# Kernel tuning notes

Hardware: AMD Instinct MI355X
Metric: run time of the kernel (lower is better)

The kernel has to match this reference:

```python
"""Hybrid bidirectional encoder block (one macaron layer + final RMSNorm).

Per layer (pre-RMSNorm everywhere, plain residual adds):
  x = x + 1/2 * SwiGLU_1(RMSNorm(x))
  h = RMSNorm(x); p = h @ W_in  (single combined projection, columns partitioned)
      MLA head group    : q-latent | kv-latent | shared decoupled rotary key
      dilated head group: q | k | v
  x = x + W_out( concat[ RMSNorm_g(MLA(p)), RMSNorm_g(DilatedSWA(p)) ] )
  x = x + 1/2 * SwiGLU_2(RMSNorm(x))
y = RMSNorm(x)

Input  x: (BATCH, SEQ, D_MODEL) float32.  Output: (BATCH, SEQ, D_MODEL).
All per-layer parameters carry a leading DEPTH axis.
"""
import jax, jax.numpy as jnp
from jax import lax
import numpy as np

D_MODEL = 1024
BATCH = 32
SEQ = 2048
DEPTH = 1

D_MIX = D_MODEL
HEAD_DIM = 64
N_MLA_HEADS = D_MIX // 2 // HEAD_DIM
N_DIL_HEADS = D_MIX // 2 // HEAD_DIM
MLA_NOPE_DIM = HEAD_DIM
MLA_ROPE_DIM = HEAD_DIM // 2
MLA_V_DIM = HEAD_DIM
MLA_Q_LORA = 3 * D_MODEL // 8
MLA_KV_LORA = D_MODEL // 4
D_MLA_OUT = N_MLA_HEADS * MLA_V_DIM
D_DIL_OUT = N_DIL_HEADS * HEAD_DIM
D_IN_PROJ = MLA_Q_LORA + MLA_KV_LORA + MLA_ROPE_DIM + 3 * D_DIL_OUT
IN_SPLITS = (MLA_Q_LORA, MLA_Q_LORA + MLA_KV_LORA, MLA_Q_LORA + MLA_KV_LORA + MLA_ROPE_DIM)
DIL_PAIRS = ((128, 1), (512, 4), (2048, 16))
PARTIAL_ROT_DIM = HEAD_DIM // 4
ROPE_THETA = 500000.0
D_FF = ((8 * D_MODEL // 3 + 255) // 256) * 256
Q_BLOCK = 128
NORM_EPS = 1e-6
MASK_VALUE = -1e30


def rms_norm(x, g):
    xf = x.astype(jnp.float32)
    y = xf * lax.rsqrt(jnp.mean(xf * xf, axis=-1, keepdims=True) + NORM_EPS)
    return (y * g.astype(jnp.float32)).astype(x.dtype)


def swiglu(x, w_gate, w_up, w_down):
    return (jax.nn.silu(x @ w_gate) * (x @ w_up)) @ w_down


def rope_tables(seq, rot_dim, dtype):
    half = rot_dim // 2
    inv_freq = ROPE_THETA ** (-jnp.arange(half, dtype=jnp.float32) * (2.0 / rot_dim))
    ang = jnp.arange(seq, dtype=jnp.float32)[:, None] * inv_freq[None, :]
    return jnp.cos(ang).astype(dtype), jnp.sin(ang).astype(dtype)


def apply_rope(x, cos, sin):
    half = cos.shape[-1]
    c = cos[:, None, :]
    s = sin[:, None, :]
    x1 = x[..., :half]
    x2 = x[..., half:2 * half]
    return jnp.concatenate([x1 * c - x2 * s, x2 * c + x1 * s, x[..., 2 * half:]], axis=-1)


def dense_attention(q, k, v):
    b, s, h, dk = q.shape
    nb = s // Q_BLOCK
    scale = dk ** -0.5
    qb = q.reshape(b, nb, Q_BLOCK, h, dk).transpose(1, 0, 2, 3, 4)

    def one_block(qblk):
        sc = jnp.einsum('bqhd,bkhd->bhqk', qblk, k, preferred_element_type=jnp.float32) * scale
        p = jax.nn.softmax(sc, axis=-1)
        return jnp.einsum('bhqk,bkhd->bqhd', p.astype(v.dtype), v)

    out = lax.map(one_block, qb)
    return out.transpose(1, 0, 2, 3, 4).reshape(b, s, h, v.shape[-1])


def banded_attention(q, k, v, half):
    L, dh = q.shape[-2], q.shape[-1]
    lead = q.shape[:-2]
    blk = min(Q_BLOCK, L)
    nb = -(-L // blk)
    lp = nb * blk
    span = blk + 2 * half
    pad_lead = [(0, 0)] * len(lead)
    qp = jnp.pad(q, pad_lead + [(0, lp - L), (0, 0)])
    kp = jnp.pad(k, pad_lead + [(half, lp - L + half), (0, 0)])
    vp = jnp.pad(v, pad_lead + [(half, lp - L + half), (0, 0)])
    idx = np.arange(nb)[:, None] * blk + np.arange(span)[None, :]
    kb = jnp.take(kp, idx, axis=-2)
    vb = jnp.take(vp, idx, axis=-2)
    qb = qp.reshape(*lead, nb, blk, dh)
    sc = jnp.einsum('...nqd,...nkd->...nqk', qb, kb, preferred_element_type=jnp.float32) * (dh ** -0.5)
    key_pos = idx - half
    t = np.arange(span)[None, :]
    qi = np.arange(blk)[:, None]
    band = (t >= qi) & (t <= qi + 2 * half)
    valid = (key_pos >= 0) & (key_pos < L)
    mask = band[None, :, :] & valid[:, None, :]
    sc = jnp.where(mask, sc, MASK_VALUE)
    m = jnp.max(sc, axis=-1, keepdims=True)
    p = jnp.exp(sc - m)
    denom = jnp.sum(p, axis=-1, keepdims=True)
    o = jnp.einsum('...nqk,...nkd->...nqd', (p / denom).astype(v.dtype), vb)
    lse = (m + jnp.log(denom))[..., 0]
    o = o.reshape(*lead, lp, dh)[..., :L, :]
    lse = lse.reshape(*lead, lp)[..., :L]
    return o, lse


def dilated_attention(q, k, v):
    b, s, h, dh = q.shape
    outs, lses = [], []
    for window, dil in DIL_PAIRS:
        L = s // dil

        def strided(t):
            return t.reshape(b, L, dil, h, dh).transpose(0, 2, 3, 1, 4)

        o, lse = banded_attention(strided(q), strided(k), strided(v), window // (2 * dil))
        outs.append(o.transpose(0, 3, 1, 2, 4).reshape(b, s, h, dh))
        lses.append(lse.transpose(0, 3, 1, 2).reshape(b, s, h))
    w = jax.nn.softmax(jnp.stack(lses, axis=0), axis=0)
    return jnp.einsum('nbsh,nbshd->bshd', w.astype(q.dtype), jnp.stack(outs, axis=0))


def _dense(key, fan_in, fan_out):
    return jax.random.normal(key, (DEPTH, fan_in, fan_out), jnp.float32) * fan_in ** -0.5


def _gain(key, dim):
    return 1.0 + 0.02 * jax.random.normal(key, (DEPTH, dim), jnp.float32)


def setup_inputs(seed: int = 0) -> dict:
    key = jax.random.key(seed)
    ks = jax.random.split(key, 20)
    return {
        "x": jax.random.normal(ks[0], (BATCH, SEQ, D_MODEL), jnp.float32),
        "ffn1_norm": _gain(ks[1], D_MODEL),
        "ffn1_w_gate": _dense(ks[2], D_MODEL, D_FF),
        "ffn1_w_up": _dense(ks[3], D_MODEL, D_FF),
        "ffn1_w_down": _dense(ks[4], D_FF, D_MODEL),
        "mix_norm": _gain(ks[5], D_MODEL),
        "w_in": _dense(ks[6], D_MODEL, D_IN_PROJ),
        "mla_q_norm": _gain(ks[7], MLA_Q_LORA),
        "mla_w_uq": _dense(ks[8], MLA_Q_LORA, N_MLA_HEADS * (MLA_NOPE_DIM + MLA_ROPE_DIM)),
        "mla_kv_norm": _gain(ks[9], MLA_KV_LORA),
        "mla_w_ukv": _dense(ks[10], MLA_KV_LORA, N_MLA_HEADS * (MLA_NOPE_DIM + MLA_V_DIM)),
        "mla_out_norm": _gain(ks[11], D_MLA_OUT),
        "dil_out_norm": _gain(ks[12], D_DIL_OUT),
        "w_out": _dense(ks[13], D_MIX, D_MODEL),
        "ffn2_norm": _gain(ks[14], D_MODEL),
        "ffn2_w_gate": _dense(ks[15], D_MODEL, D_FF),
        "ffn2_w_up": _dense(ks[16], D_MODEL, D_FF),
        "ffn2_w_down": _dense(ks[17], D_FF, D_MODEL),
        "final_norm": 1.0 + 0.02 * jax.random.normal(ks[18], (D_MODEL,), jnp.float32),
    }


def reference(x, ffn1_norm, ffn1_w_gate, ffn1_w_up, ffn1_w_down, mix_norm, w_in,
              mla_q_norm, mla_w_uq, mla_kv_norm, mla_w_ukv, mla_out_norm, dil_out_norm,
              w_out, ffn2_norm, ffn2_w_gate, ffn2_w_up, ffn2_w_down, final_norm):
    b, s, _ = x.shape
    cos_p, sin_p = rope_tables(s, PARTIAL_ROT_DIM, x.dtype)
    cos_m, sin_m = rope_tables(s, MLA_ROPE_DIM, x.dtype)
    for l in range(DEPTH):
        x = x + 0.5 * swiglu(rms_norm(x, ffn1_norm[l]), ffn1_w_gate[l], ffn1_w_up[l], ffn1_w_down[l])

        h = rms_norm(x, mix_norm[l])
        proj = h @ w_in[l]
        c_q, c_kv, k_rope, qkv_dil = jnp.split(proj, IN_SPLITS, axis=-1)

        q = (rms_norm(c_q, mla_q_norm[l]) @ mla_w_uq[l]).reshape(b, s, N_MLA_HEADS, MLA_NOPE_DIM + MLA_ROPE_DIM)
        q_mla = jnp.concatenate([q[..., :MLA_NOPE_DIM], apply_rope(q[..., MLA_NOPE_DIM:], cos_m, sin_m)], axis=-1)
        kv = (rms_norm(c_kv, mla_kv_norm[l]) @ mla_w_ukv[l]).reshape(b, s, N_MLA_HEADS, MLA_NOPE_DIM + MLA_V_DIM)
        k_nope = kv[..., :MLA_NOPE_DIM]
        v_mla = kv[..., MLA_NOPE_DIM:]
        k_r = apply_rope(k_rope[:, :, None, :], cos_m, sin_m)
        k_mla = jnp.concatenate([k_nope, jnp.broadcast_to(k_r, (b, s, N_MLA_HEADS, MLA_ROPE_DIM))], axis=-1)
        o_mla = dense_attention(q_mla, k_mla, v_mla).reshape(b, s, D_MLA_OUT)

        qkv = qkv_dil.reshape(b, s, 3, N_DIL_HEADS, HEAD_DIM)
        q_d = apply_rope(qkv[:, :, 0], cos_p, sin_p)
        k_d = apply_rope(qkv[:, :, 1], cos_p, sin_p)
        v_d = qkv[:, :, 2]
        o_dil = dilated_attention(q_d, k_d, v_d).reshape(b, s, D_DIL_OUT)

        mixed = jnp.concatenate([rms_norm(o_mla, mla_out_norm[l]), rms_norm(o_dil, dil_out_norm[l])], axis=-1)
        x = x + mixed @ w_out[l]

        x = x + 0.5 * swiglu(rms_norm(x, ffn2_norm[l]), ffn2_w_gate[l], ffn2_w_up[l], ffn2_w_down[l])
    return rms_norm(x, final_norm)
```

## Files before the change

### kernel.hip

```cpp
#include <hip/hip_runtime.h>
#include <hip/hip_cooperative_groups.h>
#include <cmath>
#include <cstdio>
#include <cstdint>
namespace pg8 {
#define PG8_LAS __attribute__((address_space(3)))
typedef unsigned short bf16_t;
typedef short bf16x8 __attribute__((ext_vector_type(8)));
typedef float f32x4 __attribute__((ext_vector_type(4)));
typedef unsigned u32x4 __attribute__((ext_vector_type(4)));
constexpr int BM = 256, BK = 64, HALF = 128, HTB = HALF * BK * 2  , STAGE_BYTES = 8 * HTB, NXCD = 8, WGM = 8;

__host__ __device__ __forceinline__ int lds_byte(int r, int c) { const int st = (r >> 4) * 2 + (c >> 5), rr = r & 15, cc = c & 31, ob = rr * 64 + cc * 2; return st * 1024 + (ob ^ (((ob >> 9) & 1) << 5)); }
__host__ __device__ __forceinline__ void stage_rc(int b, int& R, int& C) { const int st = b / 1024, sb = b % 1024, swz = sb ^ (((sb >> 9) & 1) << 5); R = (st >> 1) * 16 + swz / 64; C = (st & 1) * 32 + (swz % 64) / 2; }
__host__ __device__ __forceinline__ int perm32(int rho) { const int n = rho >> 4, i = rho & 15; return 8 * (i >> 2) + 4 * n + (i & 3); }

struct Unit { int pm, pn; };
struct Gemm { const bf16_t* A; const bf16_t* Bt; int M, N, K; };

struct StaticOrder {
    int nM, nN, nwg, G, c;
    __host__ __device__ void init(int M, int N, int G_, int c_) { nM = M / BM; nN = N / BM; nwg = nM * nN; G = G_; c = c_; }
    __host__ __device__ bool next(int i, Unit& u) const {
        const long L = (long)i * G + c; if (L >= nwg) return false;
// ... 703 lines not shown
    float ltot;
    { auto rr = __builtin_amdgcn_permlane32_swap(__float_as_uint(lrun), __float_as_uint(lrun), false, false); ltot = __uint_as_float(rr[0]) + __uint_as_float(rr[1]); }
    if (hi == 0) wsc[r32] = fast_rcp(ltot);
    LAS bf16_t* stg = (LAS bf16_t*)(lds + ATT_OST + wid * 4096);
#pragma unroll
    for (int g = 0; g < 4; ++g) {
        const f32x4 iv = *(LAS const f32x4*)(wsc + 8 * g + 4 * hi);
#pragma unroll
        for (int e = 0; e < 4; ++e) {
            const int r = 4 * g + e, orow = crow(r, hi);
            stg[orow * 64 + r32] = (bf16_t)(cvt_pk_bf16(o0[r] * iv[e], 0.f) & 0xffffu);
            stg[orow * 64 + 32 + r32] = (bf16_t)(cvt_pk_bf16(o1[r] * iv[e], 0.f) & 0xffffu);
        }
    }
#pragma unroll
    for (int it = 0; it < 4; ++it) {
        const int row = it * 8 + (lane >> 3), ch = lane & 7;
        const u32x4 v = *(LAS const u32x4*)(stg + row * 64 + ch * 8);
        if constexpr (DIL) { const size_t tok = kb + (size_t)(pq0 + row) * dil + res; *(u32x4*)(io.OD + (size_t)br * NT * 512 + tok * 512 + h * 64 + ch * 8) = v; }
        else *(u32x4*)(io.OMIX + (kb + pq0 + row) * 1024 + h * 64 + ch * 8) = v;
    }
    if constexpr (DIL) { if (hi == 0) { const size_t tok = kb + (size_t)pq * dil + res; io.LSE[((size_t)br * NT + tok) * 8 + h] = mref + __builtin_amdgcn_logf(ltot); } }
}
#undef ATT_TOK
#undef ATT_GLOADK
#undef ATT_GLOADV
#undef ATT_LSTOREK
#undef ATT_LSTOREV
#undef ATT_SB
#undef ATT_EXPU
#undef ATT_PK

constexpr int DIL_RS = 144;
constexpr int DIL_K = 0, DIL_V = 384 * DIL_RS, DIL_OST = 2 * 384 * DIL_RS, DIL_WSC = DIL_OST + NWAVES * 4096, DIL_LDS = DIL_WSC + NWAVES * 256;
struct DilUnit { int b, h, br, dil, L, resu, q0, nrows; };
__device__ __forceinline__ DilUnit dil_decode(int unit) {
    DilUnit d; const int bh = unit / 24, k = unit % 24, j = k & 7; d.br = k >> 3; d.b = bh >> 3; d.h = bh & 7;
    if (d.br == 0) { d.dil = 1; d.L = 2048; d.resu = 0; d.q0 = 256 * j; d.nrows = 384; }
    else if (d.br == 1) { d.dil = 4; d.L = 512; d.resu = j >> 1; d.q0 = 256 * (j & 1); d.nrows = 384; }
    else { d.dil = 16; d.L = 128; d.resu = 2 * j; d.q0 = 0; d.nrows = 256; }
    return d;
}
__device__ __forceinline__ size_t dil_tok(const DilUnit& d, int s) {
    const size_t kb = (size_t)d.b * SEQ;
    if (d.br < 2) { int p = d.q0 - 64 + s; p = p < 0 ? 0 : (p > d.L - 1 ? d.L - 1 : p); return kb + (size_t)p * d.dil + d.resu; }
    return kb + (size_t)(s & 127) * 16 + (size_t)(d.resu + (s >> 7));
}
__device__ __forceinline__ void dil_phase(LAS unsigned char* lds, const AttnIO& io, int bx, int G) {
    int tid_ = threadIdx.x; asm volatile("" : "+v"(tid_));
    const int tid = tid_, lane = tid & 63, wid = __builtin_amdgcn_readfirstlane(tid >> 6), r32 = lane & 31, hi = lane >> 5;
    const int lrow = tid >> 3, lch = tid & 7;
    const int krow = (r32 & 19) | ((r32 & 4) << 1) | ((r32 & 8) >> 1);
    const int i16 = lane & 15, g16 = lane >> 4;
    const int voff = DIL_V + (8 * hi + (i16 >> 2)) * DIL_RS + (16 * (g16 & 1) + 4 * (i16 & 3)) * 2;
    LAS float* wsc = (LAS float*)(lds + DIL_WSC + wid * 256);
    LAS bf16_t* stg = (LAS bf16_t*)(lds + DIL_OST + wid * 4096);
    constexpr int NUNITS = 256 * 24;
    u32x4 gk[6], gv[6]; bf16x8 qn[4];
#define DIL_WAVE(d, TLO, NTW, KOFS, PQ, RES) \
    int TLO, NTW, KOFS, PQ, RES; \
    if ((d).br < 2) { TLO = wid >> 1; NTW = 3; KOFS = (d).q0 - 64; PQ = (d).q0 + wid * 32 + r32; RES = (d).resu; } \
    else { const int hw_ = wid >> 2; TLO = 2 * hw_; NTW = 2; KOFS = -128 * hw_; PQ = (wid & 3) * 32 + r32; RES = (d).resu + hw_; }
#define DIL_PREFETCH(unit) do { \
        const DilUnit d_ = dil_decode(unit); \
        _Pragma("unroll") for (int i = 0; i < 6; ++i) { const int row_ = lrow + 64 * i; \
            if (row_ < d_.nrows) { const size_t tok_ = dil_tok(d_, row_); gk[i] = *(const u32x4*)(io.KD + tok_ * 512 + d_.h * 64 + lch * 8); gv[i] = *(const u32x4*)(io.VD + tok_ * 512 + d_.h * 64 + lch * 8); } } \
        DIL_WAVE(d_, tlo_, ntw_, kofs_, pq_, res_) (void)tlo_; (void)ntw_; (void)kofs_; \
        const bf16_t* qp_ = io.QD + ((size_t)d_.b * SEQ + (size_t)pq_ * d_.dil + res_) * 512 + d_.h * 64; \
        _Pragma("unroll") for (int ks = 0; ks < 4; ++ks) qn[ks] = *(const bf16x8*)(qp_ + ks * 16 + hi * 8); \
    } while (0)
    int unit = bx;
    if (unit < NUNITS) DIL_PREFETCH(unit);
    for (; unit < NUNITS; unit += G) {
        const DilUnit d = dil_decode(unit);
#pragma unroll
        for (int i = 0; i < 6; ++i) { const int row = lrow + 64 * i;
            if (row < d.nrows) { *(LAS u32x4*)(lds + DIL_K + row * DIL_RS + lch * 16) = gk[i]; *(LAS u32x4*)(lds + DIL_V + row * DIL_RS + lch * 16) = gv[i]; } }
        bf16x8 qf[4];
#pragma unroll
        for (int ks = 0; ks < 4; ++ks) qf[ks] = qn[ks];
        __syncthreads();
        if (unit + G < NUNITS) DIL_PREFETCH(unit + G);
        DIL_WAVE(d, tlo, ntw, kofs, pq, res)
        const int pq0 = pq - r32;
        f32x16 o0 = {}, o1 = {};
        float mrun = -1e30f, lrun = 0.f;
        for (int tt = 0; tt < ntw; ++tt) {
            const int t = tlo + tt;
            LAS const unsigned char* Kb = lds + DIL_K + (64 * t + krow) * DIL_RS + hi * 16;
            f32x16 s0 = {}, s1 = {};
#pragma unroll
            for (int ks = 0; ks < 4; ++ks) {
                const bf16x8 a0 = *(LAS const bf16x8*)(Kb + ks * 32), a1 = *(LAS const bf16x8*)(Kb + 32 * DIL_RS + ks * 32);
                s0 = __builtin_amdgcn_mfma_f32_32x32x16_bf16(a0, qf[ks], s0, 0, 0, 0);
                s1 = __builtin_amdgcn_mfma_f32_32x32x16_bf16(a1, qf[ks], s1, 0, 0, 0);
            }
            {
                const int P0 = 64 * t + kofs;
                const bool full = (P0 >= pq0 - 33) && (P0 + 63 <= pq0 + 64) && (P0 >= 0) && (P0 + 63 < d.L);
                if (!full) {
                    const int lo = max(pq - 64, 0) - P0 - 8 * hi, span = min(pq + 64, d.L - 1) - max(pq - 64, 0);
#pragma unroll
                    for (int r = 0; r < 16; ++r) {
                        const int i0 = 16 * (r >> 3) + (r & 7);
                        s0[r] = ((unsigned)(i0 - lo) <= (unsigned)span) ? s0[r] : -INFINITY;
                        s1[r] = ((unsigned)(i0 + 32 - lo) <= (unsigned)span) ? s1[r] : -INFINITY;
                    }
                }
            }
            float ma = fmaxf(fmaxf(s0[0], s0[1]), s1[0]), mb = fmaxf(fmaxf(s0[2], s0[3]), s1[1]);
            ma = fmaxf(fmaxf(ma, s1[2]), s1[3]);
#pragma unroll
            for (int r = 4; r < 16; r += 4) { ma = fmaxf(fmaxf(ma, s0[r]), s0[r + 1]); mb = fmaxf(fmaxf(mb, s0[r + 2]), s0[r + 3]); ma = fmaxf(fmaxf(ma, s1[r]), s1[r + 1]); mb = fmaxf(fmaxf(mb, s1[r + 2]), s1[r + 3]); }
            float mx = fmaxf(ma, mb);
            { auto rr = __builtin_amdgcn_permlane32_swap(__float_as_uint(mx), __float_as_uint(mx), false, false); mx = fmaxf(__uint_as_float(rr[0]), __uint_as_float(rr[1])); }
            const float mnew = fmaxf(mrun, mx), alpha = fast_exp2(mrun - mnew);
            mrun = mnew;
            float ps0 = 0.f, ps1 = 0.f;
#pragma unroll
            for (int r = 0; r < 16; ++r) { s0[r] = fast_exp2(s0[r] - mnew); s1[r] = fast_exp2(s1[r] - mnew); ps0 += s0[r]; ps1 += s1[r]; }
            lrun = lrun * alpha + (ps0 + ps1);
            if (__any(alpha != 1.0f)) {
                if (hi == 0) wsc[r32] = alpha;
#pragma unroll
                for (int g = 0; g < 4; ++g) {
                    const f32x4 av = *(LAS const f32x4*)(wsc + 8 * g + 4 * hi);
#pragma unroll
                    for (int e = 0; e < 4; ++e) { o0[4 * g + e] *= av[e]; o1[4 * g + e] *= av[e]; }
                }
            }
            const bf16x8 pa0 = pack8(s0, 0), pa1 = pack8(s0, 8), pa2 = pack8(s1, 0), pa3 = pack8(s1, 8);
            LAS const unsigned char* Vb = lds + voff + 64 * t * DIL_RS;
#pragma unroll
            for (int j = 0; j < 4; ++j) {
                const bf16x8 pa = j == 0 ? pa0 : (j == 1 ? pa1 : (j == 2 ? pa2 : pa3));
                LAS const unsigned char* vp = Vb + j * 16 * DIL_RS;
                const s16x4 a = vtr(vp), bq = vtr(vp + 4 * DIL_RS), c = vtr(vp + 64), dd = vtr(vp + 64 + 4 * DIL_RS);
                const bf16x8 vf0 = (bf16x8){a[0], a[1], a[2], a[3], bq[0], bq[1], bq[2], bq[3]};
                const bf16x8 vf1 = (bf16x8){c[0], c[1], c[2], c[3], dd[0], dd[1], dd[2], dd[3]};
                o0 = __builtin_amdgcn_mfma_f32_32x32x16_bf16(pa, vf0, o0, 0, 0, 0);
                o1 = __builtin_amdgcn_mfma_f32_32x32x16_bf16(pa, vf1, o1, 0, 0, 0);
            }
        }
        float ltot;
        { auto rr = __builtin_amdgcn_permlane32_swap(__float_as_uint(lrun), __float_as_uint(lrun), false, false); ltot = __uint_as_float(rr[0]) + __uint_as_float(rr[1]); }
        if (hi == 0) wsc[r32] = fast_rcp(ltot);
#pragma unroll
        for (int g = 0; g < 4; ++g) {
            const f32x4 iv = *(LAS const f32x4*)(wsc + 8 * g + 4 * hi);
#pragma unroll
            for (int e = 0; e < 4; ++e) {
                const int r = 4 * g + e, orow = crow(r, hi);
                stg[orow * 64 + r32] = (bf16_t)(cvt_pk_bf16(o0[r] * iv[e], 0.f) & 0xffffu);
                stg[orow * 64 + 32 + r32] = (bf16_t)(cvt_pk_bf16(o1[r] * iv[e], 0.f) & 0xffffu);
            }
        }
        const size_t kb = (size_t)d.b * SEQ;
#pragma unroll
        for (int it = 0; it < 4; ++it) {
            const int row = it * 8 + (lane >> 3), ch = lane & 7;
            const u32x4 v = *(LAS const u32x4*)(stg + row * 64 + ch * 8);
            const size_t tok = kb + (size_t)(pq0 + row) * d.dil + res;
            *(u32x4*)(io.OD + (size_t)d.br * NT * 512 + tok * 512 + d.h * 64 + ch * 8) = v;
        }
        if (hi == 0) { const size_t tok = kb + (size_t)pq * d.dil + res; io.LSE[((size_t)d.br * NT + tok) * 8 + d.h] = mrun + __builtin_amdgcn_logf(ltot); }
        __syncthreads();
    }
#undef DIL_WAVE
#undef DIL_PREFETCH
}

__device__ __forceinline__ float wave_sum(float v) {
#pragma unroll
    for (int o = 1; o < 64; o <<= 1) v += __shfl_xor(v, o);
    return v;
}
__device__ __forceinline__ void tr_block(const float* W, int K, int N, const float* gain, bf16_t* WT, int k0, int n0, int dst_row0, LAS float* scr, int lane) {
#pragma unroll 8
    for (int i = 0; i < 32; ++i) {
        const int kk = 2 * i + (lane >> 5);
        float v = W[(size_t)(k0 + kk) * N + n0 + (lane & 31)];
        if (gain) v *= gain[k0 + kk];
        scr[kk * 33 + (lane & 31)] = v;
    }
    asm volatile("s_waitcnt lgkmcnt(0)" ::: "memory");
    const int c = lane & 7;
#pragma unroll
    for (int j = 0; j < 4; ++j) {
        const int n = (lane >> 3) + 8 * j; const LAS float* s = scr + (8 * c) * 33 + n;
        u32x4 o; o.x = cvt_pk_bf16(s[0 * 33], s[1 * 33]); o.y = cvt_pk_bf16(s[2 * 33], s[3 * 33]); o.z = cvt_pk_bf16(s[4 * 33], s[5 * 33]); o.w = cvt_pk_bf16(s[6 * 33], s[7 * 33]);
        *(u32x4*)(WT + (size_t)(dst_row0 + n) * K + k0 + 8 * c) = o;
    }
    asm volatile("s_waitcnt lgkmcnt(0)" ::: "memory");
}

#define XB_TMO      128
#define XB_XCNT(j)  (256  + 64 * (j))
#define XB_XSUB(j)  (1280 + 64 * (j))
#define XB_XGEN(j)  (2304 + 64 * (j))
#define XB_TOP      3328
#define XB_TOPGEN   3392
#define XCD_BAR_WORDS 3456
#define XB_SPIN_CAP (1u << 18)

__device__ __forceinline__ unsigned xb_ld(unsigned* p)              { return __hip_atomic_load(p, __ATOMIC_RELAXED, __HIP_MEMORY_SCOPE_AGENT); }
__device__ __forceinline__ unsigned xb_add(unsigned* p, unsigned v) { return __hip_atomic_fetch_add(p, v, __ATOMIC_RELAXED, __HIP_MEMORY_SCOPE_AGENT); }
__device__ __forceinline__ unsigned xb_xcc_id() { return (unsigned)__builtin_amdgcn_s_getreg((3 << 11) | 20) & 0xFu; }
#define XB_SPIN(cond, bar) do { unsigned _sp = 0; while (cond) { __builtin_amdgcn_s_sleep(1); \
    if ((++_sp & 255u) == 0u) { if (xb_ld(&(bar)[XB_TMO])) break; if (_sp > XB_SPIN_CAP) { atomicAdd(&(bar)[XB_TMO], 1u); break; } } } } while (0)

struct XcdBarrier {
    unsigned* bar; unsigned x;
    volatile LAS unsigned* st;
};

__device__ __forceinline__ XcdBarrier xcd_barrier_post(unsigned* bar, volatile LAS unsigned* st) {
    XcdBarrier b; b.bar = bar; b.x = xb_xcc_id(); b.st = st;
    if (threadIdx.x == 0) (void)xb_add(&bar[XB_XCNT(b.x)], 1u);
    return b;
}
__device__ __forceinline__ void xcd_barrier_complete(unsigned* bar, unsigned x, unsigned& nloc, unsigned& nx) {
    const unsigned G = gridDim.x * gridDim.y * gridDim.z;
    unsigned sum, cnt, mine, sp = 0u;
    for (;;) {
        sum = 0u; cnt = 0u; mine = 0u;
#pragma unroll
        for (unsigned j = 0; j < 16; ++j) { const unsigned c = xb_ld(&bar[XB_XCNT(j)]); sum += c; cnt += (c > 0u) ? 1u : 0u; mine = (j == x) ? c : mine; }
        if (sum == G) break;
        __builtin_amdgcn_s_sleep(1);
        if ((++sp & 255u) == 0u) { if (xb_ld(&bar[XB_TMO])) break; if (sp > XB_SPIN_CAP) { atomicAdd(&bar[XB_TMO], 1u); break; } }
    }
    nloc = mine > 0u ? mine : 1u; nx = cnt > 0u ? cnt : 1u;
}

__device__ __forceinline__ void xcd_barrier(const XcdBarrier& b) {
    asm volatile("s_waitcnt vmcnt(0)" ::: "memory");
    __syncthreads();
    if (threadIdx.x == 0) {
        unsigned* bar = b.bar;
        __builtin_amdgcn_s_waitcnt(0);
        unsigned nloc = b.st[0], nx = b.st[1];
        if (nloc == 0u) { xcd_barrier_complete(bar, b.x, nloc, nx); b.st[0] = nloc; b.st[1] = nx; }
        const unsigned old = xb_add(&bar[XB_XSUB(b.x)], 1u);
        const unsigned gen = old / nloc;
        if (old + 1u == (gen + 1u) * nloc) {
            __builtin_amdgcn_fence(__ATOMIC_RELEASE, "agent");
            asm volatile("s_waitcnt vmcnt(0)" ::: "memory");
            const unsigned og = xb_add(&bar[XB_TOP], 1u);
            const unsigned tg = og / nx;
            if (og + 1u == (tg + 1u) * nx) xb_add(&bar[XB_TOPGEN], 1u);
            else XB_SPIN(xb_ld(&bar[XB_TOPGEN]) == tg, bar);
            __builtin_amdgcn_fence(__ATOMIC_ACQUIRE, "agent");
            xb_add(&bar[XB_XGEN(b.x)], 1u);
            asm volatile("s_waitcnt vmcnt(0)" ::: "memory");
        } else {
            XB_SPIN(xb_ld(&bar[XB_XGEN(b.x)]) == gen, bar);
            __builtin_amdgcn_fence(__ATOMIC_ACQUIRE, "agent");
            asm volatile("s_waitcnt vmcnt(0)" ::: "memory");
        }
    }
    __syncthreads();
}

struct Args {
    const float* in[19]; float* out; unsigned char* ws;
};

__global__ void __launch_bounds__(NWAVES * 64) mk_fwd(Args a) {
    extern __shared__ __attribute__((aligned(16))) unsigned char lds_raw[];
    LAS unsigned char* lds = (LAS unsigned char*)lds_raw;
    cg::grid_group grid = cg::this_grid();
    const int tid = threadIdx.x, lane = tid & 63, wave = __builtin_amdgcn_readfirstlane(tid >> 6);
    const int G = gridDim.x, bx = blockIdx.x;
    const int gw = bx * NWAVES + wave, NGW = G * NWAVES;
    unsigned char* ws = a.ws;
    const float* x = a.in[0];
    const float *g_ffn1 = a.in[1], *w1g = a.in[2], *w1u = a.in[3], *w1d = a.in[4], *g_mix = a.in[5], *w_in = a.in[6], *g_q = a.in[7], *w_uq = a.in[8], *g_kv = a.in[9], *w_ukv = a.in[10],
                *g_mo = a.in[11], *g_do = a.in[12], *w_out = a.in[13], *g_ffn2 = a.in[14], *w2g = a.in[15], *w2u = a.in[16], *w2d = a.in[17], *g_fin = a.in[18];
    float* X = a.out;
    bf16_t *W1GU = (bf16_t*)(ws + WS_W1GU), *W1D = (bf16_t*)(ws + WS_W1D), *W2GU = (bf16_t*)(ws + WS_W2GU), *W2D = (bf16_t*)(ws + WS_W2D), *WIN = (bf16_t*)(ws + WS_WIN),
           *WUQ = (bf16_t*)(ws + WS_WUQ), *WUKV = (bf16_t*)(ws + WS_WUKV), *WOUT = (bf16_t*)(ws + WS_WOUT);
    float *COSM = (float*)(ws + WS_ROPE), *SINM = COSM + 2048 * 16, *COSP = SINM + 2048 * 16, *SINP = COSP + 2048 * 8;
    float *SS0 = (float*)(ws + WS_SS0), *SS1 = (float*)(ws + WS_SS1), *SS2 = (float*)(ws + WS_SS2), *SS3 = (float*)(ws + WS_SS3), *SSQ = (float*)(ws + WS_SSQ), *SSKV = (float*)(ws + WS_SSKV);
    bf16_t *XB = (bf16_t*)(ws + WS_XB), *KVM = (bf16_t*)a.out, *HB = (bf16_t*)(ws + WS_H), *OD = (bf16_t*)(ws + WS_OD0), *OMIX = (bf16_t*)(ws + WS_OMIX);
    float* LSE = (float*)(ws + WS_LSE);
    bf16_t *QD = (bf16_t*)(ws + WS_QD), *KD = (bf16_t*)(ws + WS_KD), *VD = (bf16_t*)(ws + WS_VD), *CQ = (bf16_t*)(ws + WS_CQ), *CKV = (bf16_t*)(ws + WS_CKV), *KR = (bf16_t*)(ws + WS_KR), *QM = (bf16_t*)(ws + WS_QM);

    volatile LAS unsigned* xb_st = (volatile LAS unsigned*)(lds + DIL_LDS);
    if (tid < 2) xb_st[tid] = 0u;
    unsigned* xb_words = (unsigned*)(ws + WS_BAR);
    unsigned* pan_cnt = xb_words + 4096;
    if (bx == 0) for (int i = tid; i < 4096 + 256 * 64; i += NWAVES * 64) xb_words[i] = 0u;
    {
        LAS float* scr = (LAS float*)(lds + wave * 16384);
        constexpr int I_GU = 16 * 88, I_D = 44 * 32, I_IN = 16 * 69, I_UQ = 6 * 24, I_UKV = 4 * 32, I_OUT = 16 * 32;
        constexpr int NITEMS = 2 * (2 * I_GU + I_D) + I_IN + I_UQ + I_UKV + I_OUT;
        for (int it = gw; it < NITEMS; it += NGW) {
            int r = it;
            if (r < 2 * (2 * I_GU + I_D)) {
                const int f = r / (2 * I_GU + I_D); r -= f * (2 * I_GU + I_D);
                const float* gg = f ? g_ffn2 : g_ffn1; const float* wg = f ? w2g : w1g; const float* wu = f ? w2u : w1u; const float* wd = f ? w2d : w1d;
                bf16_t* GU = f ? W2GU : W1GU; bf16_t* DD = f ? W2D : W1D;
                if (r < 2 * I_GU) { const int s = r >= I_GU; const int q = s ? r - I_GU : r; const int kb_ = q / 88, nb = q % 88, n0 = 32 * nb;
                    tr_block(s ? wu : wg, 1024, FF, gg, GU, 64 * kb_, n0, 256 * (n0 >> 7) + 128 * s + (n0 & 127), scr, lane); }
                else { r -= 2 * I_GU; const int kb_ = r / 32, nb = r % 32; tr_block(wd, FF, 1024, nullptr, DD, 64 * kb_, 32 * nb, 32 * nb, scr, lane); }
                continue;
            }
            r -= 2 * (2 * I_GU + I_D);
            if (r < I_IN) { const int kb_ = r / 69, nb = r % 69, n0 = 32 * nb;
                int dst;
                if (n0 < 384) dst = 1536 + n0; else if (n0 < 640) dst = 2048 + (n0 - 384); else if (n0 < 672) dst = 1920 + (n0 - 640);
                else if (n0 < 1184) dst = n0 - 672; else if (n0 < 1696) dst = 512 + (n0 - 1184); else dst = 1024 + (n0 - 1696);
                tr_block(w_in, 1024, 2208, g_mix, WIN, 64 * kb_, n0, dst, scr, lane); continue; }
            r -= I_IN;
            if (r < I_UQ) { const int kb_ = r / 24, nb = r % 24; tr_block(w_uq, 384, 768, g_q, WUQ, 64 * kb_, 32 * nb, 32 * nb, scr, lane); continue; }
            r -= I_UQ;
            if (r < I_UKV) { const int kb_ = r / 32, nb = r % 32; tr_block(w_ukv, 256, 1024, g_kv, WUKV, 64 * kb_, 32 * nb, 32 * nb, scr, lane); continue; }
            r -= I_UKV;
            { const int kb_ = r / 32, nb = r % 32, k0 = 64 * kb_; tr_block(w_out, 1024, 1024, k0 < 512 ? g_mo : g_do - 512, WOUT, k0, 32 * nb, 32 * nb, scr, lane); }
        }
        for (int i = bx * 512 + tid; i < 96 * 1024 / 8; i += G * 512) *(u32x4*)(WIN + (size_t)1952 * 1024 + (size_t)i * 8) = (u32x4){0u, 0u, 0u, 0u};
        for (int i = bx * 512 + tid; i < 2048 * 24; i += G * 512) {
            int pos, fi; float invf; float *cdst, *sdst;
            if (i < 2048 * 16) { pos = i >> 4; fi = i & 15; invf = exp2f(-(float)fi * (1.0f / 16.0f) * 18.931568569324174f); cdst = COSM + i; sdst = SINM + i; }
            else { const int k = i - 2048 * 16; pos = k >> 3; fi = k & 7; invf = exp2f(-(float)fi * (1.0f / 8.0f) * 18.931568569324174f); cdst = COSP + k; sdst = SINP + k; }
            const float ang = (float)pos * invf;
            const double rev = (double)ang * 0.15915494309189535; const float fr_ = (float)(rev - floor(rev));
            *cdst = __builtin_amdgcn_cosf(fr_); *sdst = __builtin_amdgcn_sinf(fr_);
        }
        for (int row0 = gw * 4; row0 < NT; row0 += NGW * 4) {
            f32x4 v[4][4];
#pragma unroll
            for (int q = 0; q < 4; ++q) { const f32x4* xr = (const f32x4*)(x + (size_t)(row0 + q) * DM) + lane;
#pragma unroll
                for (int j = 0; j < 4; ++j) v[q][j] = xr[64 * j]; }
#pragma unroll
            for (int q = 0; q < 4; ++q) {
                float sacc = 0.f; unsigned long long* o8 = (unsigned long long*)(XB + (size_t)(row0 + q) * DM) + lane;
#pragma unroll
                for (int j = 0; j < 4; ++j) { sacc += sq4(v[q][j]); o8[64 * j] = (unsigned long long)cvt_pk_bf16(v[q][j][0], v[q][j][1]) | ((unsigned long long)cvt_pk_bf16(v[q][j][2], v[q][j][3]) << 32); }
                sacc = wave_sum(sacc);
                if (lane < 16) SS0[(size_t)(row0 + q) * 16 + lane] = lane == 0 ? sacc : 0.f;
            }
        }
    }
    grid.sync();
    const XcdBarrier xb = xcd_barrier_post(xb_words, xb_st);
    {
        pg8::Gemm g{XB, W1GU, NT, 2 * FF, DM}; pg8::StaticOrder S; S.init(NT, 2 * FF, G, bx);
        EpiGateUp E{HB, SS0, (LAS float*)(lds + 131072)};
        pg8::gemm_phase<EpiGateUp, pg8::StaticOrder, true, true>(lds, g, S, E);
    }
    xcd_barrier(xb);
    {
        pg8::Gemm g{HB, W1D, NT, DM, FF}; pg8::StaticOrder S; S.init(NT, DM, G, bx);
        EpiResid E{XB, SS1, 0.5f};
        pg8::gemm_phase<EpiResid, pg8::StaticOrder, true, true>(lds, g, S, E);
    }
    xcd_barrier(xb);
    {
        pg8::Gemm g{XB, WIN, NT, 2304, DM}; pg8::StaticOrder S; S.init(NT, 2304, G, bx);
        EpiInProj E{SS1, QD, KD, VD, CQ, CKV, KR, SSQ, SSKV, COSM, SINM, COSP, SINP, (LAS float*)(lds + 131072)};
        pg8::gemm_phase<EpiInProj, pg8::StaticOrder, true, true>(lds, g, S, E);
    }
    xcd_barrier(xb);
    {
        { pg8::Gemm g{CQ, WUQ, NT, 768, 384}; pg8::StaticOrder S; S.init(NT, 768, G, bx); EpiQ E{SSQ, QM, COSM, SINM, (LAS float*)(lds + 131072)};
          pg8::gemm_phase<EpiQ, pg8::StaticOrder, true, true>(lds, g, S, E); }
        { pg8::Gemm g{CKV, WUKV, NT, 1024, 256}; pg8::StaticOrder S; S.init(NT, 1024, G, bx); EpiKV E{SSKV, KVM, (LAS float*)(lds + 131072)};
          pg8::gemm_phase<EpiKV, pg8::StaticOrder, true, true>(lds, g, S, E); }
        __syncthreads();
        AttnIO io{QM, KVM, KR, OMIX, QD, KD, VD, OD, LSE};
        dil_phase(lds, io, bx, G);
    }
    xcd_barrier(xb);
    {
        AttnIO io{QM, KVM, KR, OMIX, QD, KD, VD, OD, LSE};
        for (int u = bx; u < 256 * 8; u += G) attn_unit<false>(lds, io, u);
    }
    xcd_barrier(xb);
    for (int row = gw; row < NT; row += NGW) {
        {
            u32x4* p = (u32x4*)(OMIX + (size_t)row * 1024 + lane * 8); const u32x4 w = *p; float v[8];
#pragma unroll
            for (int e = 0; e < 4; ++e) { v[2 * e] = __uint_as_float(w[e] << 16); v[2 * e + 1] = __uint_as_float(w[e] & 0xffff0000u); }
            float s = 0.f;
#pragma unroll
            for (int e = 0; e < 8; ++e) s += v[e] * v[e];
            const float rs = rsqrtf(wave_sum(s) * (1.0f / 512.0f) + EPS);
            u32x4 o; o.x = cvt_pk_bf16(v[0] * rs, v[1] * rs); o.y = cvt_pk_bf16(v[2] * rs, v[3] * rs); o.z = cvt_pk_bf16(v[4] * rs, v[5] * rs); o.w = cvt_pk_bf16(v[6] * rs, v[7] * rs);
            *p = o;
        }
        {
            const int hd = lane >> 3;
            const float l0 = LSE[((size_t)0 * NT + row) * 8 + hd], l1 = LSE[((size_t)1 * NT + row) * 8 + hd], l2 = LSE[((size_t)2 * NT + row) * 8 + hd];
            const float mx = fmaxf(l0, fmaxf(l1, l2));
            float w0 = fast_exp2(l0 - mx), w1 = fast_exp2(l1 - mx), w2 = fast_exp2(l2 - mx);
            const float inv = 1.0f / (w0 + w1 + w2); w0 *= inv; w1 *= inv; w2 *= inv;
            float v[8];
#pragma unroll
            for (int e = 0; e < 8; ++e) v[e] = 0.f;
#pragma unroll
            for (int n = 0; n < 3; ++n) {
                const u32x4 w = *(const u32x4*)(OD + (size_t)n * NT * 512 + (size_t)row * 512 + lane * 8); const float wn = n == 0 ? w0 : (n == 1 ? w1 : w2);
#pragma unroll
                for (int e = 0; e < 4; ++e) { v[2 * e] += wn * __uint_as_float(w[e] << 16); v[2 * e + 1] += wn * __uint_as_float(w[e] & 0xffff0000u); }
            }
            float s = 0.f;
#pragma unroll
            for (int e = 0; e < 8; ++e) s += v[e] * v[e];
            const float rs = rsqrtf(wave_sum(s) * (1.0f / 512.0f) + EPS);
            u32x4 o; o.x = cvt_pk_bf16(v[0] * rs, v[1] * rs); o.y = cvt_pk_bf16(v[2] * rs, v[3] * rs); o.z = cvt_pk_bf16(v[4] * rs, v[5] * rs); o.w = cvt_pk_bf16(v[6] * rs, v[7] * rs);
            *(u32x4*)(OMIX + (size_t)row * 1024 + 512 + lane * 8) = o;
        }
    }
    xcd_barrier(xb);
    {
        pg8::Gemm g{OMIX, WOUT, NT, DM, DM}; pg8::StaticOrder S; S.init(NT, DM, G, bx);
        EpiResid E{XB, SS2, 1.0f};
        pg8::gemm_phase<EpiResid, pg8::StaticOrder, true, true>(lds, g, S, E);
    }
    xcd_barrier(xb);
    {
        pg8::Gemm g{XB, W2GU, NT, 2 * FF, DM}; pg8::StaticOrder S; S.init(NT, 2 * FF, G, bx);
        EpiGateUp E{HB, SS2, (LAS float*)(lds + 131072)};
        pg8::gemm_phase<EpiGateUp, pg8::StaticOrder, true, true>(lds, g, S, E);
    }
    xcd_barrier(xb);
    {
        pg8::Gemm g{HB, W2D, NT, DM, FF}; pg8::StaticOrder S; S.init(NT, DM, G, bx);
        EpiFinal E{XB, X, SS3, pan_cnt, g_fin, (LAS float*)(lds + 131072)};
        pg8::gemm_phase<EpiFinal, pg8::StaticOrder, true, true>(lds, g, S, E);
    }
}

extern "C" void kernel_launch(void* const* d_in, const int* in_sizes, int n_in, void* d_out, int out_size, void* d_ws, size_t ws_size, hipStream_t stream) {
    constexpr int LDS_BYTES = 147456; static_assert(DIL_LDS + 64 <= LDS_BYTES, "LDS map");
    static int grid = 0;
    if (grid == 0) {
        if (n_in != 19 || in_sizes[0] != NT * DM || out_size != NT * DM || ws_size < WS_END) {
            fprintf(stderr, "kernel_launch: unexpected problem geometry (n_in %d, in0 %d, out %d, ws %zu); nothing launched\n", n_in, n_in > 0 ? in_sizes[0] : -1, out_size, ws_size); grid = -1; return; }
        int dev = 0, cus = 0, per_cu = 0;
        hipGetDevice(&dev); hipDeviceGetAttribute(&cus, hipDeviceAttributeMultiprocessorCount, dev);
        if (hipFuncSetAttribute((const void*)mk_fwd, hipFuncAttributeMaxDynamicSharedMemorySize, LDS_BYTES) != hipSuccess) { fprintf(stderr, "kernel_launch: hipFuncSetAttribute failed\n"); grid = -1; return; }
        if (hipOccupancyMaxActiveBlocksPerMultiprocessor(&per_cu, (const void*)mk_fwd, NWAVES * 64, LDS_BYTES) != hipSuccess || per_cu < 1) { fprintf(stderr, "kernel_launch: occupancy query says %d blocks per CU\n", per_cu); per_cu = 1; }
        (void)hipGetLastError();
        grid = cus;
    }
    if (grid < 0) return;
    Args a{};
    for (int i = 0; i < 19; ++i) a.in[i] = (const float*)d_in[i];
    a.out = (float*)d_out; a.ws = (unsigned char*)d_ws;
    void* args[] = {&a};
    hipError_t e = hipLaunchCooperativeKernel((const void*)mk_fwd, dim3(grid), dim3(NWAVES * 64), args, LDS_BYTES, stream);
    if (e != hipSuccess) fprintf(stderr, "kernel_launch: cooperative launch failed: %s (grid %d)\n", hipGetErrorString(e), grid);
}
```

Baseline: 3.594 ms.

## Restrict dilated attention to band tiles, widen weight transpose, batch norm-mix rows

Dilated attention now computes scores only for the five 32-key tiles that cover the ±64 band around each query block. It masks only the edge tiles and does a single-pass softmax, with no online rescaling, in place of looping over 64-key tiles. This is meant to skip MFMA work outside the band and drop the per-tile max/alpha bookkeeping. The weight pre-transpose moves to 64x64 blocks for most matrices, which means fewer items. The output-norm/LSE-mix pass loads four rows per wave up front so memory latency overlaps. The code relies on the new srow0 indexing matching the LDS layout for every branch, and holding all five score tiles raises register pressure.

Result: no change. 3.551 ms (-1.2%).

```diff
diff --git a/kernel.hip b/kernel.hip
--- a/kernel.hip
+++ b/kernel.hip
@@ -809,64 +809,57 @@
         __syncthreads();
         if (unit + G < NUNITS) DIL_PREFETCH(unit + G);
         DIL_WAVE(d, tlo, ntw, kofs, pq, res)
+        (void)tlo; (void)ntw; (void)kofs;
         const int pq0 = pq - r32;
+        const int srow0 = (d.br < 2) ? (pq0 - d.q0) : (128 * (wid >> 2) + pq0 - 64);
+        f32x16 sc[5];
+#pragma unroll
+        for (int i = 0; i < 5; ++i) {
+            const int P0 = pq0 - 64 + 32 * i;
+            if (P0 >= 0 && P0 < d.L) {
+                LAS const unsigned char* Kb = lds + DIL_K + (srow0 + 32 * i + krow) * DIL_RS + hi * 16;
+                f32x16 acc = {};
+#pragma unroll
+                for (int ks = 0; ks < 4; ++ks) acc = __builtin_amdgcn_mfma_f32_32x32x16_bf16(*(LAS const bf16x8*)(Kb + ks * 32), qf[ks], acc, 0, 0, 0);
+                if (i == 0 || i == 4) {
+                    const int dd = r32 - 8 * hi;
+#pragma unroll
+                    for (int r = 0; r < 16; ++r) { const int cr = 16 * (r >> 3) + (r & 7); const bool ok = (i == 0) ? (cr >= dd) : (cr <= dd); acc[r] = ok ? acc[r] : -INFINITY; }
+                }
+                sc[i] = acc;
+            } else {
+#pragma unroll
+                for (int r = 0; r < 16; ++r) sc[i][r] = -INFINITY;
+            }
+        }
+        float mx = sc[2][0];
+#pragma unroll
+        for (int i = 0; i < 5; ++i)
+#pragma unroll
+            for (int r = 0; r < 16; r += 2) mx = fmaxf(fmaxf(mx, sc[i][r]), sc[i][r + 1]);
+        { auto rr = __builtin_amdgcn_permlane32_swap(__float_as_uint(mx), __float_as_uint(mx), false, false); mx = fmaxf(__uint_as_float(rr[0]), __uint_as_float(rr[1])); }
+        const float mrun = mx;
+        float lrun = 0.f;
         f32x16 o0 = {}, o1 = {};
-        float mrun = -1e30f, lrun = 0.f;
-        for (int tt = 0; tt < ntw; ++tt) {
-            const int t = tlo + tt;
-            LAS const unsigned char* Kb = lds + DIL_K + (64 * t + krow) * DIL_RS + hi * 16;
-            f32x16 s0 = {}, s1 = {};
-#pragma unroll
-            for (int ks = 0; ks < 4; ++ks) {
-                const bf16x8 a0 = *(LAS const bf16x8*)(Kb + ks * 32), a1 = *(LAS const bf16x8*)(Kb + 32 * DIL_RS + ks * 32);
-                s0 = __builtin_amdgcn_mfma_f32_32x32x16_bf16(a0, qf[ks], s0, 0, 0, 0);
-                s1 = __builtin_amdgcn_mfma_f32_32x32x16_bf16(a1, qf[ks], s1, 0, 0, 0);
-            }
-            {
-                const int P0 = 64 * t + kofs;
-                const bool full = (P0 >= pq0 - 33) && (P0 + 63 <= pq0 + 64) && (P0 >= 0) && (P0 + 63 < d.L);
-                if (!full) {
-                    const int lo = max(pq - 64, 0) - P0 - 8 * hi, span = min(pq + 64, d.L - 1) - max(pq - 64, 0);
-#pragma unroll
-                    for (int r = 0; r < 16; ++r) {
-                        const int i0 = 16 * (r >> 3) + (r & 7);
-                        s0[r] = ((unsigned)(i0 - lo) <= (unsigned)span) ? s0[r] : -INFINITY;
-                        s1[r] = ((unsigned)(i0 + 32 - lo) <= (unsigned)span) ? s1[r] : -INFINITY;
-                    }
-                }
-            }
-            float ma = fmaxf(fmaxf(s0[0], s0[1]), s1[0]), mb = fmaxf(fmaxf(s0[2], s0[3]), s1[1]);
-            ma = fmaxf(fmaxf(ma, s1[2]), s1[3]);
-#pragma unroll
-            for (int r = 4; r < 16; r += 4) { ma = fmaxf(fmaxf(ma, s0[r]), s0[r + 1]); mb = fmaxf(fmaxf(mb, s0[r + 2]), s0[r + 3]); ma = fmaxf(fmaxf(ma, s1[r]), s1[r + 1]); mb = fmaxf(fmaxf(mb, s1[r + 2]), s1[r + 3]); }
-            float mx = fmaxf(ma, mb);
-            { auto rr = __builtin_amdgcn_permlane32_swap(__float_as_uint(mx), __float_as_uint(mx), false, false); mx = fmaxf(__uint_as_float(rr[0]), __uint_as_float(rr[1])); }
-            const float mnew = fmaxf(mrun, mx), alpha = fast_exp2(mrun - mnew);
-            mrun = mnew;
-            float ps0 = 0.f, ps1 = 0.f;
-#pragma unroll
-            for (int r = 0; r < 16; ++r) { s0[r] = fast_exp2(s0[r] - mnew); s1[r] = fast_exp2(s1[r] - mnew); ps0 += s0[r]; ps1 += s1[r]; }
-            lrun = lrun * alpha + (ps0 + ps1);
-            if (__any(alpha != 1.0f)) {
-                if (hi == 0) wsc[r32] = alpha;
-#pragma unroll
-                for (int g = 0; g < 4; ++g) {
-                    const f32x4 av = *(LAS const f32x4*)(wsc + 8 * g + 4 * hi);
-#pragma unroll
-                    for (int e = 0; e < 4; ++e) { o0[4 * g + e] *= av[e]; o1[4 * g + e] *= av[e]; }
-                }
-            }
-            const bf16x8 pa0 = pack8(s0, 0), pa1 = pack8(s0, 8), pa2 = pack8(s1, 0), pa3 = pack8(s1, 8);
-            LAS const unsigned char* Vb = lds + voff + 64 * t * DIL_RS;
-#pragma unroll
-            for (int j = 0; j < 4; ++j) {
-                const bf16x8 pa = j == 0 ? pa0 : (j == 1 ? pa1 : (j == 2 ? pa2 : pa3));
-                LAS const unsigned char* vp = Vb + j * 16 * DIL_RS;
-                const s16x4 a = vtr(vp), bq = vtr(vp + 4 * DIL_RS), c = vtr(vp + 64), dd = vtr(vp + 64 + 4 * DIL_RS);
-                const bf16x8 vf0 = (bf16x8){a[0], a[1], a[2], a[3], bq[0], bq[1], bq[2], bq[3]};
-                const bf16x8 vf1 = (bf16x8){c[0], c[1], c[2], c[3], dd[0], dd[1], dd[2], dd[3]};
-                o0 = __builtin_amdgcn_mfma_f32_32x32x16_bf16(pa, vf0, o0, 0, 0, 0);
-                o1 = __builtin_amdgcn_mfma_f32_32x32x16_bf16(pa, vf1, o1, 0, 0, 0);
+#pragma unroll
+        for (int i = 0; i < 5; ++i) {
+            const int P0 = pq0 - 64 + 32 * i;
+            if (P0 >= 0 && P0 < d.L) {
+                float ps = 0.f;
+#pragma unroll
+                for (int r = 0; r < 16; ++r) { sc[i][r] = fast_exp2(sc[i][r] - mrun); ps += sc[i][r]; }
+                lrun += ps;
+                const bf16x8 pa0 = pack8(sc[i], 0), pa1 = pack8(sc[i], 8);
+                LAS const unsigned char* Vb = lds + voff + (srow0 + 32 * i) * DIL_RS;
+#pragma unroll
+                for (int j = 0; j < 2; ++j) {
+                    LAS const unsigned char* vp = Vb + j * 16 * DIL_RS;
+                    const s16x4 a = vtr(vp), bq = vtr(vp + 4 * DIL_RS), c = vtr(vp + 64), dq = vtr(vp + 64 + 4 * DIL_RS);
+                    const bf16x8 vf0 = (bf16x8){a[0], a[1], a[2], a[3], bq[0], bq[1], bq[2], bq[3]};
+                    const bf16x8 vf1 = (bf16x8){c[0], c[1], c[2], c[3], dq[0], dq[1], dq[2], dq[3]};
+                    o0 = __builtin_amdgcn_mfma_f32_32x32x16_bf16(j == 0 ? pa0 : pa1, vf0, o0, 0, 0, 0);
+                    o1 = __builtin_amdgcn_mfma_f32_32x32x16_bf16(j == 0 ? pa0 : pa1, vf1, o1, 0, 0, 0);
+                }
             }
         }
         float ltot;
@@ -916,6 +909,28 @@
     for (int j = 0; j < 4; ++j) {
         const int n = (lane >> 3) + 8 * j; const LAS float* s = scr + (8 * c) * 33 + n;
         u32x4 o; o.x = cvt_pk_bf16(s[0 * 33], s[1 * 33]); o.y = cvt_pk_bf16(s[2 * 33], s[3 * 33]); o.z = cvt_pk_bf16(s[4 * 33], s[5 * 33]); o.w = cvt_pk_bf16(s[6 * 33], s[7 * 33]);
+        *(u32x4*)(WT + (size_t)(dst_row0 + n) * K + k0 + 8 * c) = o;
+    }
+    asm volatile("s_waitcnt lgkmcnt(0)" ::: "memory");
+}
+
+__device__ __forceinline__ void tr_block64(const float* W, int K, int N, const float* gain, bf16_t* WT, int k0, int n0, int dst_row0, LAS float* scr, int lane) {
+    const int kk = lane >> 4, n4 = lane & 15;
+    f32x4 v[16];
+#pragma unroll
+    for (int i = 0; i < 16; ++i) v[i] = *(const f32x4*)(W + (size_t)(k0 + 4 * i + kk) * N + n0 + 4 * n4);
+#pragma unroll
+    for (int i = 0; i < 16; ++i) {
+        const float g = gain ? gain[k0 + 4 * i + kk] : 1.0f;
+        LAS float* d = scr + (4 * i + kk) * 65 + 4 * n4;
+        d[0] = v[i][0] * g; d[1] = v[i][1] * g; d[2] = v[i][2] * g; d[3] = v[i][3] * g;
+    }
+    asm volatile("s_waitcnt lgkmcnt(0)" ::: "memory");
+    const int c = lane & 7;
+#pragma unroll
+    for (int it = 0; it < 8; ++it) {
+        const int n = it * 8 + (lane >> 3); const LAS float* s = scr + (8 * c) * 65 + n;
+        u32x4 o; o.x = cvt_pk_bf16(s[0 * 65], s[1 * 65]); o.y = cvt_pk_bf16(s[2 * 65], s[3 * 65]); o.z = cvt_pk_bf16(s[4 * 65], s[5 * 65]); o.w = cvt_pk_bf16(s[6 * 65], s[7 * 65]);
         *(u32x4*)(WT + (size_t)(dst_row0 + n) * K + k0 + 8 * c) = o;
     }
     asm volatile("s_waitcnt lgkmcnt(0)" ::: "memory");
@@ -1019,32 +1034,32 @@
     unsigned* pan_cnt = xb_words + 4096;
     if (bx == 0) for (int i = tid; i < 4096 + 256 * 64; i += NWAVES * 64) xb_words[i] = 0u;
     {
-        LAS float* scr = (LAS float*)(lds + wave * 16384);
-        constexpr int I_GU = 16 * 88, I_D = 44 * 32, I_IN = 16 * 69, I_UQ = 6 * 24, I_UKV = 4 * 32, I_OUT = 16 * 32;
-        constexpr int NITEMS = 2 * (2 * I_GU + I_D) + I_IN + I_UQ + I_UKV + I_OUT;
+        LAS float* scr = (LAS float*)(lds + wave * 16640);
+        constexpr int J_GU = 16 * 44, J_D = 44 * 16, J_FFN = 2 * J_GU + J_D, J_UQ = 6 * 12, J_UKV = 4 * 16, J_OUT = 16 * 16, I_IN = 16 * 69;
+        constexpr int NITEMS = 2 * J_FFN + J_UQ + J_UKV + J_OUT + I_IN;
         for (int it = gw; it < NITEMS; it += NGW) {
             int r = it;
-            if (r < 2 * (2 * I_GU + I_D)) {
-                const int f = r / (2 * I_GU + I_D); r -= f * (2 * I_GU + I_D);
+            if (r < 2 * J_FFN) {
+                const int f = r / J_FFN; r -= f * J_FFN;
                 const float* gg = f ? g_ffn2 : g_ffn1; const float* wg = f ? w2g : w1g; const float* wu = f ? w2u : w1u; const float* wd = f ? w2d : w1d;
                 bf16_t* GU = f ? W2GU : W1GU; bf16_t* DD = f ? W2D : W1D;
-                if (r < 2 * I_GU) { const int s = r >= I_GU; const int q = s ? r - I_GU : r; const int kb_ = q / 88, nb = q % 88, n0 = 32 * nb;
-                    tr_block(s ? wu : wg, 1024, FF, gg, GU, 64 * kb_, n0, 256 * (n0 >> 7) + 128 * s + (n0 & 127), scr, lane); }
-                else { r -= 2 * I_GU; const int kb_ = r / 32, nb = r % 32; tr_block(wd, FF, 1024, nullptr, DD, 64 * kb_, 32 * nb, 32 * nb, scr, lane); }
+                if (r < 2 * J_GU) { const int s = r >= J_GU; const int q = s ? r - J_GU : r; const int kb_ = q / 44, nb = q % 44, n0 = 64 * nb;
+                    tr_block64(s ? wu : wg, 1024, FF, gg, GU, 64 * kb_, n0, 256 * (n0 >> 7) + 128 * s + (n0 & 127), scr, lane); }
+                else { r -= 2 * J_GU; const int kb_ = r / 16, nb = r % 16; tr_block64(wd, FF, 1024, nullptr, DD, 64 * kb_, 64 * nb, 64 * nb, scr, lane); }
                 continue;
             }
-            r -= 2 * (2 * I_GU + I_D);
-            if (r < I_IN) { const int kb_ = r / 69, nb = r % 69, n0 = 32 * nb;
+            r -= 2 * J_FFN;
+            if (r < J_UQ) { const int kb_ = r / 12, nb = r % 12; tr_block64(w_uq, 384, 768, g_q, WUQ, 64 * kb_, 64 * nb, 64 * nb, scr, lane); continue; }
+            r -= J_UQ;
+            if (r < J_UKV) { const int kb_ = r / 16, nb = r % 16; tr_block64(w_ukv, 256, 1024, g_kv, WUKV, 64 * kb_, 64 * nb, 64 * nb, scr, lane); continue; }
+            r -= J_UKV;
+            if (r < J_OUT) { const int kb_ = r / 16, nb = r % 16, k0 = 64 * kb_; tr_block64(w_out, 1024, 1024, k0 < 512 ? g_mo : g_do - 512, WOUT, k0, 64 * nb, 64 * nb, scr, lane); continue; }
+            r -= J_OUT;
+            { const int kb_ = r / 69, nb = r % 69, n0 = 32 * nb;
                 int dst;
                 if (n0 < 384) dst = 1536 + n0; else if (n0 < 640) dst = 2048 + (n0 - 384); else if (n0 < 672) dst = 1920 + (n0 - 640);
                 else if (n0 < 1184) dst = n0 - 672; else if (n0 < 1696) dst = 512 + (n0 - 1184); else dst = 1024 + (n0 - 1696);
-                tr_block(w_in, 1024, 2208, g_mix, WIN, 64 * kb_, n0, dst, scr, lane); continue; }
-            r -= I_IN;
-            if (r < I_UQ) { const int kb_ = r / 24, nb = r % 24; tr_block(w_uq, 384, 768, g_q, WUQ, 64 * kb_, 32 * nb, 32 * nb, scr, lane); continue; }
-            r -= I_UQ;
-            if (r < I_UKV) { const int kb_ = r / 32, nb = r % 32; tr_block(w_ukv, 256, 1024, g_kv, WUKV, 64 * kb_, 32 * nb, 32 * nb, scr, lane); continue; }
-            r -= I_UKV;
-            { const int kb_ = r / 32, nb = r % 32, k0 = 64 * kb_; tr_block(w_out, 1024, 1024, k0 < 512 ? g_mo : g_do - 512, WOUT, k0, 32 * nb, 32 * nb, scr, lane); }
+                tr_block(w_in, 1024, 2208, g_mix, WIN, 64 * kb_, n0, dst, scr, lane); }
         }
         for (int i = bx * 512 + tid; i < 96 * 1024 / 8; i += G * 512) *(u32x4*)(WIN + (size_t)1952 * 1024 + (size_t)i * 8) = (u32x4){0u, 0u, 0u, 0u};
         for (int i = bx * 512 + tid; i < 2048 * 24; i += G * 512) {
@@ -1106,39 +1121,51 @@
         for (int u = bx; u < 256 * 8; u += G) attn_unit<false>(lds, io, u);
     }
     xcd_barrier(xb);
-    for (int row = gw; row < NT; row += NGW) {
-        {
-            u32x4* p = (u32x4*)(OMIX + (size_t)row * 1024 + lane * 8); const u32x4 w = *p; float v[8];
-#pragma unroll
-            for (int e = 0; e < 4; ++e) { v[2 * e] = __uint_as_float(w[e] << 16); v[2 * e + 1] = __uint_as_float(w[e] & 0xffff0000u); }
-            float s = 0.f;
-#pragma unroll
-            for (int e = 0; e < 8; ++e) s += v[e] * v[e];
-            const float rs = rsqrtf(wave_sum(s) * (1.0f / 512.0f) + EPS);
-            u32x4 o; o.x = cvt_pk_bf16(v[0] * rs, v[1] * rs); o.y = cvt_pk_bf16(v[2] * rs, v[3] * rs); o.z = cvt_pk_bf16(v[4] * rs, v[5] * rs); o.w = cvt_pk_bf16(v[6] * rs, v[7] * rs);
-            *p = o;
-        }
-        {
-            const int hd = lane >> 3;
-            const float l0 = LSE[((size_t)0 * NT + row) * 8 + hd], l1 = LSE[((size_t)1 * NT + row) * 8 + hd], l2 = LSE[((size_t)2 * NT + row) * 8 + hd];
-            const float mx = fmaxf(l0, fmaxf(l1, l2));
-            float w0 = fast_exp2(l0 - mx), w1 = fast_exp2(l1 - mx), w2 = fast_exp2(l2 - mx);
-            const float inv = 1.0f / (w0 + w1 + w2); w0 *= inv; w1 *= inv; w2 *= inv;
-            float v[8];
-#pragma unroll
-            for (int e = 0; e < 8; ++e) v[e] = 0.f;
-#pragma unroll
-            for (int n = 0; n < 3; ++n) {
-                const u32x4 w = *(const u32x4*)(OD + (size_t)n * NT * 512 + (size_t)row * 512 + lane * 8); const float wn = n == 0 ? w0 : (n == 1 ? w1 : w2);
-#pragma unroll
-                for (int e = 0; e < 4; ++e) { v[2 * e] += wn * __uint_as_float(w[e] << 16); v[2 * e + 1] += wn * __uint_as_float(w[e] & 0xffff0000u); }
-            }
-            float s = 0.f;
-#pragma unroll
-            for (int e = 0; e < 8; ++e) s += v[e] * v[e];
-            const float rs = rsqrtf(wave_sum(s) * (1.0f / 512.0f) + EPS);
-            u32x4 o; o.x = cvt_pk_bf16(v[0] * rs, v[1] * rs); o.y = cvt_pk_bf16(v[2] * rs, v[3] * rs); o.z = cvt_pk_bf16(v[4] * rs, v[5] * rs); o.w = cvt_pk_bf16(v[6] * rs, v[7] * rs);
-            *(u32x4*)(OMIX + (size_t)row * 1024 + 512 + lane * 8) = o;
+    for (int rowb = gw * 4; rowb < NT; rowb += NGW * 4) {
+        u32x4 wm[4], wd[4][3]; float ls[4][3];
+        const int hd = lane >> 3;
+#pragma unroll
+        for (int q = 0; q < 4; ++q) {
+            const int row = rowb + q;
+            wm[q] = *(const u32x4*)(OMIX + (size_t)row * 1024 + lane * 8);
+#pragma unroll
+            for (int n = 0; n < 3; ++n) { ls[q][n] = LSE[((size_t)n * NT + row) * 8 + hd]; wd[q][n] = *(const u32x4*)(OD + (size_t)n * NT * 512 + (size_t)row * 512 + lane * 8); }
+        }
+#pragma unroll
+        for (int q = 0; q < 4; ++q) {
+            const int row = rowb + q;
+            {
+                float v[8];
+#pragma unroll
+                for (int e = 0; e < 4; ++e) { v[2 * e] = __uint_as_float(wm[q][e] << 16); v[2 * e + 1] = __uint_as_float(wm[q][e] & 0xffff0000u); }
+                float s = 0.f;
+#pragma unroll
+                for (int e = 0; e < 8; ++e) s += v[e] * v[e];
+                const float rs = rsqrtf(wave_sum(s) * (1.0f / 512.0f) + EPS);
+                u32x4 o; o.x = cvt_pk_bf16(v[0] * rs, v[1] * rs); o.y = cvt_pk_bf16(v[2] * rs, v[3] * rs); o.z = cvt_pk_bf16(v[4] * rs, v[5] * rs); o.w = cvt_pk_bf16(v[6] * rs, v[7] * rs);
+                *(u32x4*)(OMIX + (size_t)row * 1024 + lane * 8) = o;
+            }
+            {
+                const float l0 = ls[q][0], l1 = ls[q][1], l2 = ls[q][2];
+                const float mx = fmaxf(l0, fmaxf(l1, l2));
+                float w0 = fast_exp2(l0 - mx), w1 = fast_exp2(l1 - mx), w2 = fast_exp2(l2 - mx);
+                const float inv = 1.0f / (w0 + w1 + w2); w0 *= inv; w1 *= inv; w2 *= inv;
+                float v[8];
+#pragma unroll
+                for (int e = 0; e < 8; ++e) v[e] = 0.f;
+#pragma unroll
+                for (int n = 0; n < 3; ++n) {
+                    const u32x4 w = wd[q][n]; const float wn = n == 0 ? w0 : (n == 1 ? w1 : w2);
+#pragma unroll
+                    for (int e = 0; e < 4; ++e) { v[2 * e] += wn * __uint_as_float(w[e] << 16); v[2 * e + 1] += wn * __uint_as_float(w[e] & 0xffff0000u); }
+                }
+                float s = 0.f;
+#pragma unroll
+                for (int e = 0; e < 8; ++e) s += v[e] * v[e];
+                const float rs = rsqrtf(wave_sum(s) * (1.0f / 512.0f) + EPS);
+                u32x4 o; o.x = cvt_pk_bf16(v[0] * rs, v[1] * rs); o.y = cvt_pk_bf16(v[2] * rs, v[3] * rs); o.z = cvt_pk_bf16(v[4] * rs, v[5] * rs); o.w = cvt_pk_bf16(v[6] * rs, v[7] * rs);
+                *(u32x4*)(OMIX + (size_t)row * 1024 + 512 + lane * 8) = o;
+            }
         }
     }
     xcd_barrier(xb);
```
